# Kernel optimization log

Measured on AMD Instinct MI355X. Metric: run time of the kernel, lower is better.

## Reference

```python
"""Hybrid decoder block: parallel gated-branch token mixing (short gated conv + native sparse attention)
with T5 relative-position bias, DeepNorm post-LayerNorm, squared-ReLU MLP and Gemma-3n-style
per-layer input embeddings.

Inputs:
  x : (BATCH, SEQ, D_MODEL) float32 residual stream
  p : (DEPTH, BATCH, SEQ, PLE_DIM) float32 per-layer input embeddings
  plus per-layer weights stacked on a leading DEPTH axis and one shared relative-bias table.
Output: (BATCH, SEQ, D_MODEL).
"""
import math
import jax, jax.numpy as jnp
from jax import lax
import numpy as np

D_MODEL = 2048
BATCH = 1
SEQ = 16384
DEPTH = 1

CONV_CH = D_MODEL
CONV_K = 3
N_HEADS = 16
N_KV_HEADS = 4
GROUP = N_HEADS // N_KV_HEADS
HEAD_DIM = 128
CMP_LEN = 32
CMP_STRIDE = 16
CMP_HIDDEN = 2 * HEAD_DIM
SLC_LEN = 64
SLC_TOPN = 16
WINDOW = 512
Q_BLOCK = 128
D_FF = 4 * D_MODEL
PLE_DIM = 256
REL_BUCKETS = 32
REL_EXACT = REL_BUCKETS // 2
REL_MAX_DIST = 4096
LN_EPS = 1e-5
NEG_INF = -1e30
FORCE_SCORE = 1e9
DN_ALPHA = (2 * DEPTH) ** 0.25
DN_BETA = (8 * DEPTH) ** -0.25


def _in_sizes():
    kv = N_KV_HEADS * HEAD_DIM
    return [CONV_CH, CONV_CH, CONV_CH, N_HEADS * HEAD_DIM, kv, kv, kv, kv, kv, kv, N_HEADS * 3, D_MODEL, D_MODEL]


def _split_in(proj):
    offsets = [int(o) for o in np.cumsum(_in_sizes())[:-1]]
    return jnp.split(proj, offsets, axis=-1)


def _layer_norm(x, g, b):
    xf = x.astype(jnp.float32)
    mu = jnp.mean(xf, axis=-1, keepdims=True)
    var = jnp.mean(jnp.square(xf - mu), axis=-1, keepdims=True)
    y = (xf - mu) * lax.rsqrt(var + LN_EPS) * g.astype(jnp.float32) + b.astype(jnp.float32)
    return y.astype(x.dtype)


def _rel_bucket(dist):
    """T5 causal bucket of distance q_pos - k_pos (clamped at 0): 16 exact, 16 log-spaced up to REL_MAX_DIST."""
    n = jnp.maximum(dist, 0)
    nf = jnp.maximum(n, 1).astype(jnp.float32)
    large = REL_EXACT + (jnp.log(nf / REL_EXACT) / math.log(REL_MAX_DIST / REL_EXACT)
                         * (REL_BUCKETS - REL_EXACT)).astype(jnp.int32)
    large = jnp.minimum(large, REL_BUCKETS - 1)
    return jnp.where(n < REL_EXACT, n, large)


def _masked_softmax(s, mask):
    p = jax.nn.softmax(jnp.where(mask, s, NEG_INF), axis=-1)
    return jnp.where(mask, p, 0.0)


def _causal_dwconv(z, w):
    C = z.shape[-1]
    return lax.conv_general_dilated(z, w[:, None, :].astype(z.dtype), window_strides=(1,),
                                    padding=[(CONV_K - 1, 0)],
                                    dimension_numbers=('NWC', 'WIO', 'NWC'),
                                    feature_group_count=C)


def _compress(k, pe, w1, w2):
    """Overlapping blocks (len CMP_LEN, stride CMP_STRIDE) + intra-block position emb -> MLP -> one key per block."""
    B, T, Hk, Dh = k.shape
    n_cmp = (T - CMP_LEN) // CMP_STRIDE + 1
    idx = jnp.arange(n_cmp)[:, None] * CMP_STRIDE + jnp.arange(CMP_LEN)[None, :]
    blocks = k[:, idx] + pe[None, None, :, None, :]
    blocks = jnp.moveaxis(blocks, 3, 2).reshape(B, n_cmp, Hk, CMP_LEN * Dh)
    return jax.nn.gelu(blocks @ w1) @ w2


def _gather_rows(kv, pos):
    return jax.vmap(jax.vmap(lambda a, i: a[i]))(kv, pos)


def _nsa(q, k_c, v_c, k_s, v_s, k_w, v_w, gates, pe_k, w1_k, w2_k, pe_v, w1_v, w2_v, rel_bias):
    """q (B,T,Hk,G,Dh); k_*/v_* (B,T,Hk,Dh); gates (B,T,Hk,G,3) in (0,1). Returns (B,T,H*Dh)."""
    B, T = q.shape[0], q.shape[1]
    scale = HEAD_DIM ** -0.5
    n_q = T // Q_BLOCK
    n_slc = T // SLC_LEN
    n_sel = min(SLC_TOPN, n_slc)

    kc = _compress(k_c, pe_k, w1_k, w2_k)
    vc = _compress(v_c, pe_v, w1_v, w2_v)
    n_cmp = kc.shape[1]
    cmp_start = jnp.arange(n_cmp) * CMP_STRIDE
    cmp_end = cmp_start + CMP_LEN - 1
    sblk = jnp.arange(n_slc)
    overlap = ((cmp_start[:, None] < (sblk[None, :] + 1) * SLC_LEN)
               & (cmp_start[:, None] + CMP_LEN > sblk[None, :] * SLC_LEN)).astype(jnp.float32)

    ks_t = jnp.transpose(k_s, (0, 2, 1, 3))
    vs_t = jnp.transpose(v_s, (0, 2, 1, 3))
    kw_pad = jnp.pad(k_w, ((0, 0), (WINDOW, 0), (0, 0), (0, 0)))
    vw_pad = jnp.pad(v_w, ((0, 0), (WINDOW, 0), (0, 0), (0, 0)))
    table = rel_bias.astype(jnp.float32)
    table_hg = table.reshape(REL_BUCKETS, N_KV_HEADS, GROUP)

    def bias_dense(dist):
        bsel = table[_rel_bucket(dist)].reshape(dist.shape + (N_KV_HEADS, GROUP))
        return jnp.transpose(bsel, (2, 3, 0, 1))

    def block_fn(args):
        qb, gb, blk = args
        t = blk * Q_BLOCK + jnp.arange(Q_BLOCK)

        dist_c = t[:, None] - cmp_end[None, :]
        s = jnp.einsum('bqhgd,bchd->bhgqc', qb, kc).astype(jnp.float32) * scale + bias_dense(dist_c)
        p_cmp = _masked_softmax(s, dist_c >= 0)
        o_cmp = jnp.einsum('bhgqc,bchd->bqhgd', p_cmp.astype(vc.dtype), vc)

        imp = jnp.einsum('bhgqc,cs->bhqs', p_cmp, overlap)
        jt = (t // SLC_LEN)[:, None]
        forced = (sblk[None, :] == 0) | (sblk[None, :] == jt) | (sblk[None, :] == jt - 1)
        future = sblk[None, :] * SLC_LEN > t[:, None]
        imp = jnp.where(forced, FORCE_SCORE, jnp.where(future, -1.0, imp))
        _, sel = lax.top_k(imp, n_sel)
        pos = (sel[..., None] * SLC_LEN + jnp.arange(SLC_LEN)).reshape(B, N_KV_HEADS, Q_BLOCK, n_sel * SLC_LEN)

        ks = _gather_rows(ks_t, pos)
        vs = _gather_rows(vs_t, pos)
        dist_s = t[None, None, :, None] - pos
        bias_s = table_hg[_rel_bucket(dist_s), jnp.arange(N_KV_HEADS)[None, :, None, None]]
        bias_s = jnp.moveaxis(bias_s, -1, 2)
        s = jnp.einsum('bqhgd,bhqkd->bhgqk', qb, ks).astype(jnp.float32) * scale + bias_s
        p_s = _masked_softmax(s, (dist_s >= 0)[:, :, None])
        o_slc = jnp.einsum('bhgqk,bhqkd->bqhgd', p_s.astype(vs.dtype), vs)

        start = blk * Q_BLOCK
        kw = lax.dynamic_slice_in_dim(kw_pad, start, Q_BLOCK + WINDOW, axis=1)
        vw = lax.dynamic_slice_in_dim(vw_pad, start, Q_BLOCK + WINDOW, axis=1)
        kpos = start - WINDOW + jnp.arange(Q_BLOCK + WINDOW)
        dist_w = t[:, None] - kpos[None, :]
        mask_w = (dist_w >= 0) & (dist_w < WINDOW) & (kpos >= 0)[None, :]
        s = jnp.einsum('bqhgd,bkhd->bhgqk', qb, kw).astype(jnp.float32) * scale + bias_dense(dist_w)
        p_w = _masked_softmax(s, mask_w)
        o_win = jnp.einsum('bhgqk,bkhd->bqhgd', p_w.astype(vw.dtype), vw)

        return gb[..., 0:1] * o_cmp + gb[..., 1:2] * o_slc + gb[..., 2:3] * o_win

    q_blocks = jnp.moveaxis(q.reshape(B, n_q, Q_BLOCK, N_KV_HEADS, GROUP, HEAD_DIM), 1, 0)
    g_blocks = jnp.moveaxis(gates.reshape(B, n_q, Q_BLOCK, N_KV_HEADS, GROUP, 3), 1, 0)
    out = lax.map(block_fn, (q_blocks, g_blocks, jnp.arange(n_q)))
    return jnp.moveaxis(out, 0, 1).reshape(B, T, N_HEADS * HEAD_DIM)


def setup_inputs(seed: int = 0) -> dict:
    key = jax.random.key(seed)
    ks = jax.random.split(key, 24)
    f32 = jnp.float32
    n_in = sum(_in_sizes())
    kv_flat = CMP_LEN * HEAD_DIM

    def nrm(k, shape, scale):
        return jax.random.normal(k, shape, f32) * scale

    return {
        "x": nrm(ks[0], (BATCH, SEQ, D_MODEL), 1.0),
        "p": nrm(ks[1], (DEPTH, BATCH, SEQ, PLE_DIM), 1.0),
        "w_in": nrm(ks[2], (DEPTH, D_MODEL, n_in), D_MODEL ** -0.5),
        "conv_w": nrm(ks[3], (DEPTH, CONV_K, CONV_CH), CONV_K ** -0.5),
        "cmp_pe_k": nrm(ks[4], (DEPTH, CMP_LEN, HEAD_DIM), 0.1),
        "cmp_w1_k": nrm(ks[5], (DEPTH, kv_flat, CMP_HIDDEN), kv_flat ** -0.5),
        "cmp_w2_k": nrm(ks[6], (DEPTH, CMP_HIDDEN, HEAD_DIM), CMP_HIDDEN ** -0.5),
        "cmp_pe_v": nrm(ks[7], (DEPTH, CMP_LEN, HEAD_DIM), 0.1),
        "cmp_w1_v": nrm(ks[8], (DEPTH, kv_flat, CMP_HIDDEN), kv_flat ** -0.5),
        "cmp_w2_v": nrm(ks[9], (DEPTH, CMP_HIDDEN, HEAD_DIM), CMP_HIDDEN ** -0.5),
        "w_conv_out": nrm(ks[10], (DEPTH, CONV_CH, D_MODEL), CONV_CH ** -0.5),
        "w_attn_out": nrm(ks[11], (DEPTH, N_HEADS * HEAD_DIM, D_MODEL), (N_HEADS * HEAD_DIM) ** -0.5),
        "w_mix_out": nrm(ks[12], (DEPTH, D_MODEL, D_MODEL), DN_BETA * D_MODEL ** -0.5),
        "ln1_g": 1.0 + nrm(ks[13], (DEPTH, D_MODEL), 0.02),
        "ln1_b": nrm(ks[14], (DEPTH, D_MODEL), 0.02),
        "w_mlp_up": nrm(ks[15], (DEPTH, D_MODEL, D_FF), D_MODEL ** -0.5),
        "w_mlp_down": nrm(ks[16], (DEPTH, D_FF, D_MODEL), DN_BETA * D_FF ** -0.5),
        "w_ple": nrm(ks[17], (DEPTH, PLE_DIM, D_MODEL), DN_BETA * PLE_DIM ** -0.5),
        "w_ple_gate": nrm(ks[18], (DEPTH, D_MODEL, D_MODEL), D_MODEL ** -0.5),
        "ln2_g": 1.0 + nrm(ks[19], (DEPTH, D_MODEL), 0.02),
        "ln2_b": nrm(ks[20], (DEPTH, D_MODEL), 0.02),
        "rel_bias": nrm(ks[21], (REL_BUCKETS, N_HEADS), 0.5),
    }


def reference(x, p, w_in, conv_w, cmp_pe_k, cmp_w1_k, cmp_w2_k, cmp_pe_v, cmp_w1_v, cmp_w2_v,
              w_conv_out, w_attn_out, w_mix_out, ln1_g, ln1_b, w_mlp_up, w_mlp_down,
              w_ple, w_ple_gate, ln2_g, ln2_b, rel_bias):
    B, T, _ = x.shape
    for i in range(DEPTH):
        proj = x @ w_in[i]
        bg, cg, hx, q, k_c, v_c, k_s, v_s, k_w, v_w, ng, ma, mb = _split_in(proj)

        y_a = (bg * _causal_dwconv(cg * hx, conv_w[i])) @ w_conv_out[i]

        kv_shape = (B, T, N_KV_HEADS, HEAD_DIM)
        o_nsa = _nsa(q.reshape(B, T, N_KV_HEADS, GROUP, HEAD_DIM),
                     k_c.reshape(kv_shape), v_c.reshape(kv_shape),
                     k_s.reshape(kv_shape), v_s.reshape(kv_shape),
                     k_w.reshape(kv_shape), v_w.reshape(kv_shape),
                     jax.nn.sigmoid(ng).reshape(B, T, N_KV_HEADS, GROUP, 3),
                     cmp_pe_k[i], cmp_w1_k[i], cmp_w2_k[i], cmp_pe_v[i], cmp_w1_v[i], cmp_w2_v[i],
                     rel_bias)
        y_b = o_nsa @ w_attn_out[i]

        mixed = jax.nn.sigmoid(ma) * y_a + jax.nn.sigmoid(mb) * y_b
        x = _layer_norm(DN_ALPHA * x + mixed @ w_mix_out[i], ln1_g[i], ln1_b[i])

        h = jnp.square(jax.nn.relu(x @ w_mlp_up[i])) @ w_mlp_down[i]
        ple = (p[i] @ w_ple[i]) * jax.nn.sigmoid(x @ w_ple_gate[i])
        x = _layer_norm(DN_ALPHA * x + h + ple, ln2_g[i], ln2_b[i])
    return x
```

## Files before the change

### kernel.hip

```cpp
#include <hip/hip_runtime.h>
#include <hip/hip_cooperative_groups.h>
#include <cstdio>
#include <cstdint>
namespace cg = cooperative_groups;

#define LAS __attribute__((address_space(3)))
typedef unsigned short bf16_t;
typedef short bf16x8 __attribute__((ext_vector_type(8)));
typedef float f32x4 __attribute__((ext_vector_type(4)));
typedef float f32x2 __attribute__((ext_vector_type(2)));
typedef unsigned u32x4 __attribute__((ext_vector_type(4)));
typedef unsigned u32x2 __attribute__((ext_vector_type(2)));

#ifndef MK_PER_PHASE
#define MK_PER_PHASE 0
#endif

constexpr int T = 16384, D = 2048, NIN = 15408, FF = 8192, PLE = 256, HK = 4, HD = 128, NCMP = 1024;
constexpr float DN_ALPHA = 1.189207115002721f;
constexpr float LN_EPS = 1e-5f;
constexpr int NWAVES = 8;
constexpr int LDS_BYTES = 147456;

constexpr size_t MiB = 1u << 20;
constexpr size_t WS_BIASK = 0, WS_BIASV = 4096;
constexpr size_t WS_XB = 1 * MiB;
constexpr size_t WS_WTUP = 1 * MiB, WS_WTDOWN = 33 * MiB;
constexpr size_t WS_WTIN = 65 * MiB;
constexpr size_t WS_WTVT = 114 * MiB;
constexpr size_t WS_WTMB = 118 * MiB;
constexpr size_t WS_WTCONV = 65 * MiB, WS_WTATTN = 73 * MiB, WS_WTMIX = 81 * MiB, WS_WTGATE = 89 * MiB, WS_WTPLE = 97 * MiB, WS_PB = 98 * MiB;
constexpr size_t WS_W1K = 126 * MiB, WS_W1V = 128 * MiB;
constexpr size_t WS_HIDK = 130 * MiB, WS_HIDV = 132 * MiB;
constexpr size_t WS_KC = 134 * MiB, WS_VCT = 135 * MiB;
constexpr size_t WS_GATES = 136 * MiB;
constexpr size_t WS_BG = 140 * MiB;
constexpr size_t WS_X1B = 140 * MiB;
constexpr size_t WS_ZZ = 204 * MiB;
constexpr size_t WS_SMB = 204 * MiB, WS_H1 = 204 * MiB;
constexpr size_t WS_Q = 268 * MiB;
constexpr size_t WS_KCS = 332 * MiB, WS_VCS = 348 * MiB, WS_KS = 364 * MiB, WS_KW = 380 * MiB, WS_VST = 396 * MiB, WS_VWT = 412 * MiB;
constexpr size_t WS_SMA = 428 * MiB;
constexpr size_t WS_PRE1 = 300 * MiB, WS_PRE2 = 364 * MiB;
constexpr size_t WS_END = 492 * MiB;

typedef __bf16 bf16x2_t __attribute__((ext_vector_type(2)));
__device__ __forceinline__ unsigned cvt_pk_bf16(float lo, float hi) { f32x2 v = {lo, hi}; bf16x2_t b = __builtin_convertvector(v, bf16x2_t); return __builtin_bit_cast(unsigned, b); }
__device__ __forceinline__ float bf_lo(unsigned w) { return __uint_as_float(w << 16); }
__device__ __forceinline__ float bf_hi(unsigned w) { return __uint_as_float(w & 0xffff0000u); }
__device__ __forceinline__ float fast_sigmoid(float x) { return __builtin_amdgcn_rcpf(1.f + __expf(-x)); }
__device__ __forceinline__ u32x4 pack8(const f32x4& a, const f32x4& b) { u32x4 w; w.x = cvt_pk_bf16(a[0], a[1]); w.y = cvt_pk_bf16(a[2], a[3]); w.z = cvt_pk_bf16(b[0], b[1]); w.w = cvt_pk_bf16(b[2], b[3]); return w; }
__device__ __forceinline__ void unpack8(const u32x4& w, f32x4& a, f32x4& b) { a[0] = bf_lo(w.x); a[1] = bf_hi(w.x); a[2] = bf_lo(w.y); a[3] = bf_hi(w.y); b[0] = bf_lo(w.z); b[1] = bf_hi(w.z); b[2] = bf_lo(w.w); b[3] = bf_hi(w.w); }

namespace pg8 {
constexpr int BM = 256, BK = 64, HALF = 128, HTB = HALF * BK * 2, STAGE_BYTES = 8 * HTB, NXCD = 8, WGM = 8;
__host__ __device__ __forceinline__ int lds_byte(int r, int c) { const int st = (r >> 4) * 2 + (c >> 5), rr = r & 15, cc = c & 31, ob = rr * 64 + cc * 2; return st * 1024 + (ob ^ (((ob >> 9) & 1) << 5)); }
__host__ __device__ __forceinline__ void stage_rc(int b, int& R, int& C) { const int st = b / 1024, sb = b % 1024, swz = sb ^ (((sb >> 9) & 1) << 5); R = (st >> 1) * 16 + swz / 64; C = (st & 1) * 32 + (swz % 64) / 2; }
__host__ __device__ __forceinline__ int perm32(int rho) { const int n = rho >> 4, i = rho & 15; return 8 * (i >> 2) + 4 * n + (i & 3); }

struct Unit { int pm, pn; };
struct Gemm { const bf16_t* A; const bf16_t* Bt; int M, N, K, lda, ldb; };

struct StaticOrder {
    int nM, nN, nwg, G, c;
    __device__ void init(int M, int N, int G_, int c_) { nM = M / BM; nN = N / BM; nwg = nM * nN; G = G_; c = c_; }
    __device__ bool next(int i, Unit& u) const {
        const long L = (long)i * G + c; if (c < 0 || L >= nwg) return false;
        int wgid = (int)L; { const int q = nwg / NXCD, r = nwg % NXCD, xcd = wgid % NXCD, off = wgid / NXCD; wgid = (xcd < r ? xcd * (q + 1) : r * (q + 1) + (xcd - r) * q) + off; }
        const int nig = WGM * nN, gid = wgid / nig, fm = gid * WGM, gsz = (nM - fm) < WGM ? (nM - fm) : WGM;
        u.pm = fm + ((wgid % nig) % gsz); u.pn = (wgid % nig) / gsz; return true;
    }
};

template <class F> struct EpiGen {
    F f;
    __device__ __forceinline__ void operator()(const f32x4 (&acc)[2][2][4][2], const Unit& u, int wr, int wc, int fr, int fq) const {
        const int row0 = u.pm * BM + wr * 64 + fr, col0 = u.pn * BM + wc * 32 + 8 * fq;
#pragma unroll
        for (int ai = 0; ai < 2; ++ai)
#pragma unroll
            for (int m = 0; m < 4; ++m) {
                const int row = row0 + ai * HALF + m * 16;
#pragma unroll
                for (int bj = 0; bj < 2; ++bj) f(row, col0 + bj * HALF, acc[ai][bj][m][0], acc[ai][bj][m][1]);
            }
// ... 68 lines not shown
#pragma unroll
            for (int b = 0; b < 2; ++b)
#pragma unroll
                for (int m = 0; m < 4; ++m)
#pragma unroll
                    for (int n = 0; n < 2; ++n) acc[a][b][m][n] = (f32x4){0.f, 0.f, 0.f, 0.f};
        cur = nxt; cA = nA; cB = nB; ++ui;
        if (wr == 1) PG8_BAR;
    }
    PG8_WAIT_V(0);
    PG8_BAR;
#undef PG8_SA
#undef PG8_SB
#undef PG8_STAGE
#undef PG8_LDA
#undef PG8_LDB
#undef PG8_MMA
#undef PG8_WAIT_V
#undef PG8_WAIT_L
#undef PG8_BAR
#undef PG8_SCHED
}
}

struct FStoreBf16 {
    bf16_t* O; int ldc; int act;
    __device__ __forceinline__ void operator()(int row, int col, f32x4 a, f32x4 b) const {
        if (act == 1) { for (int i = 0; i < 4; ++i) { a[i] = fast_sigmoid(a[i]); b[i] = fast_sigmoid(b[i]); } }
        else if (act == 2) { for (int i = 0; i < 4; ++i) { float x = fmaxf(a[i], 0.f), y = fmaxf(b[i], 0.f); a[i] = x * x; b[i] = y * y; } }
        *(u32x4*)(O + (size_t)row * ldc + col) = pack8(a, b);
    }
};
struct FStoreVT {
    bf16_t* O;
    __device__ __forceinline__ void operator()(int row, int col, f32x4 a, f32x4 b) const {
        if (row < 512) { const int hk = row >> 7, d = row & 127; *(u32x4*)(O + (size_t)hk * ((size_t)T * 128) + ((size_t)(col >> 5) << 12) + (d >> 4) * 512 + (d & 15) * 32 + (col & 31)) = pack8(a, b); }
        else { const int hk = (row - 512) >> 7, d = row & 127; *(u32x4*)(O + (size_t)512 * T + (size_t)hk * ((size_t)T * 128) + ((size_t)(col >> 5) << 12) + (d >> 4) * 512 + (d & 15) * 32 + (col & 31)) = pack8(a, b); }
    }
};
struct FGeluBias {
    bf16_t* O; int ldc; const float* bias;
    __device__ __forceinline__ void operator()(int row, int col, f32x4 a, f32x4 b) const {
        const f32x4 b0 = *(const f32x4*)(bias + col), b1 = *(const f32x4*)(bias + col + 4);
        a = a + b0; b = b + b1;
        for (int i = 0; i < 4; ++i) {
            float x = a[i]; a[i] = x * __builtin_amdgcn_rcpf(1.f + __expf(-1.5957691216057308f * (x + 0.044715f * x * x * x)));
            float y = b[i]; b[i] = y * __builtin_amdgcn_rcpf(1.f + __expf(-1.5957691216057308f * (y + 0.044715f * y * y * y)));
        }
        *(u32x4*)(O + (size_t)row * ldc + col) = pack8(a, b);
    }
};
struct FMulInplace {
    bf16_t* O; int ldc;
    __device__ __forceinline__ void operator()(int row, int col, f32x4 a, f32x4 b) const {
        bf16_t* p = O + (size_t)row * ldc + col; f32x4 g0, g1; unpack8(*(const u32x4*)p, g0, g1);
        *(u32x4*)p = pack8(a * g0, b * g1);
    }
};
struct FMulAddInplace {
    bf16_t* O; const bf16_t* Y; int ldc;
    __device__ __forceinline__ void operator()(int row, int col, f32x4 a, f32x4 b) const {
        bf16_t* p = O + (size_t)row * ldc + col; f32x4 g0, g1, y0, y1; unpack8(*(const u32x4*)p, g0, g1); unpack8(*(const u32x4*)(Y + (size_t)row * ldc + col), y0, y1);
        *(u32x4*)p = pack8(a * g0 + y0, b * g1 + y1);
    }
};
struct FResidF32 {
    float* P; const float* X; int ldc;
    __device__ __forceinline__ void operator()(int row, int col, f32x4 a, f32x4 b) const {
        const size_t o = (size_t)row * ldc + col;
        const f32x4 x0 = *(const f32x4*)(X + o), x1 = *(const f32x4*)(X + o + 4);
        *(f32x4*)(P + o) = x0 * DN_ALPHA + a; *(f32x4*)(P + o + 4) = x1 * DN_ALPHA + b;
    }
};
struct FSigmoidF32 {
    float* P; int ldc;
    __device__ __forceinline__ void operator()(int row, int col, f32x4 a, f32x4 b) const {
        for (int i = 0; i < 4; ++i) { a[i] = fast_sigmoid(a[i]); b[i] = fast_sigmoid(b[i]); }
        const size_t o = (size_t)row * ldc + col; *(f32x4*)(P + o) = a; *(f32x4*)(P + o + 4) = b;
    }
};
struct FPle {
    float* P; const bf16_t* X; int ldc;
    __device__ __forceinline__ void operator()(int row, int col, f32x4 a, f32x4 b) const {
        const size_t o = (size_t)row * ldc + col; f32x4 x0, x1; unpack8(*(const u32x4*)(X + o), x0, x1);
        const f32x4 p0 = *(const f32x4*)(P + o), p1 = *(const f32x4*)(P + o + 4);
        *(f32x4*)(P + o) = a * p0 + x0 * DN_ALPHA; *(f32x4*)(P + o + 4) = b * p1 + x1 * DN_ALPHA;
    }
};
struct FAccF32 {
    float* P; int ldc;
    __device__ __forceinline__ void operator()(int row, int col, f32x4 a, f32x4 b) const {
        const size_t o = (size_t)row * ldc + col;
        *(f32x4*)(P + o) = *(const f32x4*)(P + o) + a; *(f32x4*)(P + o + 4) = *(const f32x4*)(P + o + 4) + b;
    }
};
struct EpiInProj {
    bf16_t *zz, *bg, *q, *kv, *sma; float* gates;
    __device__ __forceinline__ void operator()(const f32x4 (&acc)[2][2][4][2], const pg8::Unit& u, int wr, int wc, int fr, int fq) const {
        const int row0 = u.pm * 256 + wr * 64 + fr, cw = wc * 32 + 8 * fq; const int pn = u.pn;
        if (pn < 16) {
#pragma unroll
            for (int ai = 0; ai < 2; ++ai)
#pragma unroll
                for (int m = 0; m < 4; ++m) { const int row = row0 + ai * 128 + m * 16;
                    *(u32x4*)(zz + (size_t)row * D + pn * 128 + cw) = pack8(acc[ai][0][m][0] * acc[ai][1][m][0], acc[ai][0][m][1] * acc[ai][1][m][1]); }
        } else if (pn < 32) {
            bf16_t* O = (pn < 24) ? bg : q; const int c0 = ((pn - 16) & 7) * 256 + cw;
#pragma unroll
            for (int ai = 0; ai < 2; ++ai)
#pragma unroll
                for (int m = 0; m < 4; ++m) { const int row = row0 + ai * 128 + m * 16;
#pragma unroll
                    for (int bj = 0; bj < 2; ++bj) *(u32x4*)(O + (size_t)row * D + c0 + bj * 128) = pack8(acc[ai][bj][m][0], acc[ai][bj][m][1]); }
        } else if (pn < 40) {
            const int c0 = (pn - 32) * 256; const int b = c0 >> 9, h0 = (c0 & 511) >> 7;
            bf16_t* O = kv + (size_t)b * ((size_t)T * 512);
#pragma unroll
            for (int ai = 0; ai < 2; ++ai)
#pragma unroll
                for (int m = 0; m < 4; ++m) { const int row = row0 + ai * 128 + m * 16;
#pragma unroll
                    for (int bj = 0; bj < 2; ++bj) {
                        const size_t off = (b >= 2) ? (((size_t)(row >> 5) << 12) + ((row >> 2) & 1) * 2048 + (cw >> 5) * 512 + (4 * ((row & 31) >> 3) + (row & 3)) * 32 + (cw & 31))
                                                    : ((size_t)row * 128 + cw);
                        *(u32x4*)(O + (size_t)(h0 + bj) * ((size_t)T * 128) + off) = pack8(acc[ai][bj][m][0], acc[ai][bj][m][1]); } }
        } else if (pn < 48) {
            const int c0 = (pn - 40) * 256 + cw;
#pragma unroll
            for (int ai = 0; ai < 2; ++ai)
#pragma unroll
                for (int m = 0; m < 4; ++m) { const int row = row0 + ai * 128 + m * 16;
#pragma unroll
                    for (int bj = 0; bj < 2; ++bj) { f32x4 a = acc[ai][bj][m][0], b = acc[ai][bj][m][1];
                        for (int i = 0; i < 4; ++i) { a[i] = fast_sigmoid(a[i]); b[i] = fast_sigmoid(b[i]); }
                        *(u32x4*)(sma + (size_t)row * D + c0 + bj * 128) = pack8(a, b); } }
        } else {
            if (cw < 48) {
#pragma unroll
                for (int ai = 0; ai < 2; ++ai)
#pragma unroll
                    for (int m = 0; m < 4; ++m) { const int row = row0 + ai * 128 + m * 16; f32x4 a = acc[ai][0][m][0], b = acc[ai][0][m][1];
                        for (int i = 0; i < 4; ++i) { a[i] = fast_sigmoid(a[i]); b[i] = fast_sigmoid(b[i]); }
                        *(f32x4*)(gates + (size_t)row * 48 + cw) = a; *(f32x4*)(gates + (size_t)row * 48 + cw + 4) = b; }
            }
        }
    }
};

struct Args {
    const float* in[22]; float* out; unsigned char* ws; int ph_lo, ph_hi, G, pad;
};

struct Ctx { int tid, lane, wave, gw, NGW, gtid, NT; LAS unsigned char* lds; };

__device__ __forceinline__ void tr_item(const float* W, int ldw, int k0, int nsrc0, bf16_t* WT, int ldt, int drow0, LAS float* scr, int lane) {
#pragma unroll 8
    for (int i = 0; i < 32; ++i) { const int kk = 2 * i + (lane >> 5); scr[kk * 33 + (lane & 31)] = W[(size_t)(k0 + kk) * ldw + nsrc0 + (lane & 31)]; }
    asm volatile("s_waitcnt lgkmcnt(0)" ::: "memory");
// ... 73 lines not shown
        const int bk = rel_bucket(max(dist, 0));
        const float sv = (e < 4 ? sa[e & 3] : sb[e & 3]) * SC_LOG2E + tab[bk * 16 + hd16];
        s[e] = ok[e] ? sv : -1e30f;
    }
    float p[8];
    if (MODE != 1) {
        float mx = fmaxf(fmaxf(fmaxf(s[0], s[1]), fmaxf(s[2], s[3])), fmaxf(fmaxf(s[4], s[5]), fmaxf(s[6], s[7])));
        mx = fmaxf(mx, __shfl_xor(mx, 16)); mx = fmaxf(mx, __shfl_xor(mx, 32));
        const float mn = fmaxf(m, mx); const float alpha = __builtin_amdgcn_exp2f(m - mn); m = mn;
        float ps = 0.f;
#pragma unroll
        for (int e = 0; e < 8; ++e) { p[e] = ok[e] ? __builtin_amdgcn_exp2f(s[e] - mn) : 0.f; ps += p[e]; }
        lsum = lsum * alpha + ps;
        if (MODE != 0) {
#pragma unroll
            for (int dt = 0; dt < 8; ++dt) O[dt] = O[dt] * alpha;
        }
    } else {
#pragma unroll
        for (int e = 0; e < 8; ++e) p[e] = ok[e] ? __builtin_amdgcn_exp2f(s[e] - m) * inv_l : 0.f;
        const int G2 = (key0 >> 2) + 2 * g;
        atomicAdd((float*)(impq + G2), (p[0] + p[1]) + (p[2] + p[3]));
        atomicAdd((float*)(impq + G2 + 1), (p[3] + p[4]) + (p[5] + p[6]) + p[7]);
        atomicAdd((float*)(impq + G2 + 2), p[7]);
    }
    if (MODE != 0) {
        u32x4 pw; pw.x = cvt_pk_bf16(p[0], p[1]); pw.y = cvt_pk_bf16(p[2], p[3]); pw.z = cvt_pk_bf16(p[4], p[5]); pw.w = cvt_pk_bf16(p[6], p[7]);
        const bf16x8 pf = __builtin_bit_cast(bf16x8, pw);
#pragma unroll
        for (int dt = 0; dt < 8; ++dt) O[dt] = __builtin_amdgcn_mfma_f32_16x16x32_bf16(vf[dt], pf, O[dt], 0, 0, 0);
    }
}

constexpr int IMP_STRIDE = 264;
__device__ __forceinline__ void attention_phase(const Ctx& C, bf16_t* qo, const bf16_t* kc, const bf16_t* vcT, const bf16_t* ks, const bf16_t* vsT,
                                                const bf16_t* kw, const bf16_t* vwT, const float* gates, const float* rel_bias) {
    LAS float* tab = (LAS float*)C.lds;
    LAS float* imp = (LAS float*)(C.lds + 4096 + C.wave * 8192);
    LAS int* lst = (LAS int*)(C.lds + 4096 + C.wave * 8192 + 4 * IMP_STRIDE * 4);
    for (int i = C.tid; i < 512; i += NWAVES * 64) tab[i] = rel_bias[i] * 1.4426950408889634f;
    __syncthreads();
    const int lane = C.lane, fr = lane & 15, g = lane >> 4, qi = fr >> 2, hd = fr & 3;
    const int hk = (int)(blockIdx.x & 3), wl = (int)(blockIdx.x >> 2) * NWAVES + C.wave, nwl = C.NGW >> 2;
    for (int qg = wl; qg < T / 4; qg += nwl) {
        const int t0 = qg * 4, tq = t0 + qi, head = hk * 4 + hd, jt = t0 >> 6;
        bf16x8 qf[4];
        { const bf16_t* qp = qo + (size_t)tq * D + head * HD + 8 * g;
#pragma unroll
          for (int dc = 0; dc < 4; ++dc) qf[dc] = *(const bf16x8*)(qp + dc * 32); }
        const float g0 = gates[(size_t)tq * 48 + head * 3 + 0], g1 = gates[(size_t)tq * 48 + head * 3 + 1], g2 = gates[(size_t)tq * 48 + head * 3 + 2];
        f32x4 OA[8];
#pragma unroll
        for (int dt = 0; dt < 8; ++dt) OA[dt] = (f32x4){0.f, 0.f, 0.f, 0.f};
        f32x4 O[8];
        for (int i = lane; i < 4 * IMP_STRIDE; i += 64) imp[i] = 0.f;
        __builtin_amdgcn_wave_barrier(); asm volatile("s_waitcnt lgkmcnt(0)" ::: "memory");
        const bf16_t* Kc = kc + (size_t)hk * NCMP * HD; const bf16_t* Vc = vcT + (size_t)hk * HD * NCMP;
        const int ncv = (t0 + 3 >= 31) ? ((t0 + 3 - 31) >> 4) + 1 : 0;
        const int nst = (ncv + 31) >> 5;
        {
            float m = -1e30f, lsum = 0.f;
            for (int st = 0; st < nst; ++st) att_step<0>(Kc, Vc, NCMP, st * 32, tq, true, qf, m, lsum, O, 0.f, tab, hd + 0 * 16 + (hk * 4), imp + qi * IMP_STRIDE, g, fr);
            float l = lsum; l += __shfl_xor(l, 16); l += __shfl_xor(l, 32);
            const float inv = l > 0.f ? 1.f / l : 0.f;
#pragma unroll
            for (int dt = 0; dt < 8; ++dt) O[dt] = (f32x4){0.f, 0.f, 0.f, 0.f};
            for (int st = 0; st < nst; ++st) att_step<1>(Kc, Vc, NCMP, st * 32, tq, true, qf, m, lsum, O, inv, tab, hd + hk * 4, imp + qi * IMP_STRIDE, g, fr);
#pragma unroll
            for (int dt = 0; dt < 8; ++dt) OA[dt] = OA[dt] + O[dt] * g0;
        }
        __builtin_amdgcn_wave_barrier(); asm volatile("s_waitcnt lgkmcnt(0)" ::: "memory");
        int nlist = 0;
        const int ncand = jt - 2;
        if (ncand <= 13) {
            if (lane <= jt) lst[lane] = lane | (0xF << 16);
            nlist = jt + 1;
        } else {
            if (lane == 0) { lst[0] = 0 | (0xF << 16); lst[1] = (jt - 1) | (0xF << 16); lst[2] = jt | (0xF << 16); }
            nlist = 3;
            for (int qq = 0; qq < 4; ++qq) {
                float v[4];
#pragma unroll
                for (int k = 0; k < 4; ++k) { const int sblk = 4 * lane + k; const float x = imp[qq * IMP_STRIDE + sblk]; v[k] = (sblk >= 1 && sblk <= jt - 2) ? x : -1.f; }
                for (int r = 0; r < 13; ++r) {
                    float lm = fmaxf(fmaxf(v[0], v[1]), fmaxf(v[2], v[3]));
                    float wm = lm;
#pragma unroll
                    for (int o = 1; o < 64; o <<= 1) wm = fmaxf(wm, __shfl_xor(wm, o));
                    const unsigned long long bal = __ballot(lm == wm);
                    const int src = __ffsll((long long)bal) - 1;
                    if (lane == src) {
                        int k = (v[0] == wm) ? 0 : (v[1] == wm) ? 1 : (v[2] == wm) ? 2 : 3;
                        if (k == 0) v[0] = -2.f; else if (k == 1) v[1] = -2.f; else if (k == 2) v[2] = -2.f; else v[3] = -2.f;
                        lst[nlist + r] = (4 * lane + k) | ((1 << qq) << 16);
                    }
                }
                nlist += 13;
            }
        }
        __builtin_amdgcn_wave_barrier(); asm volatile("s_waitcnt lgkmcnt(0)" ::: "memory");
        {
            const bf16_t* Ks = ks + (size_t)hk * T * HD; const bf16_t* Vs = vsT + (size_t)hk * T * HD;
            float m = -1e30f, lsum = 0.f;
#pragma unroll
            for (int dt = 0; dt < 8; ++dt) O[dt] = (f32x4){0.f, 0.f, 0.f, 0.f};
            for (int i = 0; i < nlist; ++i) {
                const int ent = __builtin_amdgcn_readfirstlane(lst[i]);
                const int blk = ent & 0xffff; const bool colok = ((ent >> (16 + qi)) & 1) != 0;
                att_step<3>(Ks, Vs, 0, blk * 64, tq, colok, qf, m, lsum, O, 0.f, tab, hd + hk * 4, imp, g, fr);
                att_step<3>(Ks, Vs, 0, blk * 64 + 32, tq, colok, qf, m, lsum, O, 0.f, tab, hd + hk * 4, imp, g, fr);
            }
            float l = lsum; l += __shfl_xor(l, 16); l += __shfl_xor(l, 32);
            const float sc = (l > 0.f ? 1.f / l : 0.f) * g1;
#pragma unroll
            for (int dt = 0; dt < 8; ++dt) OA[dt] = OA[dt] + O[dt] * sc;
        }
        {
            const bf16_t* Kw = kw + (size_t)hk * T * HD; const bf16_t* Vw = vwT + (size_t)hk * HD * T;
            float m = -1e30f, lsum = 0.f;
#pragma unroll
            for (int dt = 0; dt < 8; ++dt) O[dt] = (f32x4){0.f, 0.f, 0.f, 0.f};
            const int kstart = max(0, t0 - 511) & ~31;
            for (int k0 = kstart; k0 <= t0 + 3; k0 += 32) att_step<2>(Kw, Vw, T, k0, tq, true, qf, m, lsum, O, 0.f, tab, hd + hk * 4, imp, g, fr);
            float l = lsum; l += __shfl_xor(l, 16); l += __shfl_xor(l, 32);
            const float sc = (l > 0.f ? 1.f / l : 0.f) * g2;
#pragma unroll
            for (int dt = 0; dt < 8; ++dt) OA[dt] = OA[dt] + O[dt] * sc;
        }
        { bf16_t* op = qo + (size_t)tq * D + head * HD + 4 * g;
#pragma unroll
          for (int dt = 0; dt < 8; ++dt) { u32x2 w; w.x = cvt_pk_bf16(OA[dt][0], OA[dt][1]); w.y = cvt_pk_bf16(OA[dt][2], OA[dt][3]); *(u32x2*)(op + dt * 16) = w; } }
        __builtin_amdgcn_wave_barrier(); asm volatile("s_waitcnt lgkmcnt(0)" ::: "memory");
    }
}

__global__ void __launch_bounds__(NWAVES * 64, 2) fwd_megakernel(Args args) {
    extern __shared__ __attribute__((aligned(16))) unsigned char lds_raw[];
    __builtin_assume(__builtin_amdgcn_workitem_id_y() == 0); __builtin_assume(__builtin_amdgcn_workitem_id_z() == 0);
    cg::grid_group grid = cg::this_grid();
    Ctx C; C.lds = (LAS unsigned char*)lds_raw; C.tid = threadIdx.x; C.lane = C.tid & 63; C.wave = __builtin_amdgcn_readfirstlane(C.tid >> 6);
    const int G = args.G, bx = blockIdx.x;
    C.gw = bx * NWAVES + C.wave; C.NGW = G * NWAVES; C.gtid = bx * (NWAVES * 64) + C.tid; C.NT = G * NWAVES * 64;
    unsigned char* ws = args.ws;
#define x_in (args.in[0])
#define pin (args.in[1])
#define w_in (args.in[2])
// ... 67 lines not shown
            __hip_atomic_fetch_add(gbar, 1u, __ATOMIC_RELAXED, __HIP_MEMORY_SCOPE_AGENT); \
            while (__hip_atomic_load(gbar, __ATOMIC_RELAXED, __HIP_MEMORY_SCOPE_AGENT) < (unsigned)(nbar * G)) __builtin_amdgcn_s_sleep(2); \
            __builtin_amdgcn_fence(__ATOMIC_ACQUIRE, "agent"); asm volatile("s_waitcnt vmcnt(0)" ::: "memory"); } \
        __syncthreads(); \
        __builtin_amdgcn_fence(__ATOMIC_ACQUIRE, "agent"); asm volatile("s_waitcnt vmcnt(0)" ::: "memory"); } } while (0)

    if (IN(0)) {
        cvt_job(C, x_in, XB, (size_t)T * D / 8);
        tr_job(C, w_in, D, NIN, 2048, 2048, WTIN, D, 0, 128, 256);
        tr_job(C, w_in, D, NIN, 4096, 2048, WTIN, D, 128, 128, 256);
        tr_job(C, w_in, D, NIN, 0, 2048, WTIN, D, 4096, 2048, 0);
        tr_job(C, w_in, D, NIN, 6144, 2048, WTIN, D, 6144, 2048, 0);
        tr_job(C, w_in, D, NIN, 8192, 512, WTIN, D, 8192, 512, 0);
        tr_job(C, w_in, D, NIN, 8704, 512, WTIN, D, 8704, 512, 0);
        tr_job(C, w_in, D, NIN, 9216, 512, WTIN, D, 9216, 512, 0);
        tr_job(C, w_in, D, NIN, 10240, 512, WTIN, D, 9728, 512, 0);
        tr_job(C, w_in, D, NIN, 11312, 2048, WTIN, D, 10240, 2048, 0);
        tr_job(C, w_in, D, NIN, 9728, 512, WTVT, D, 0, 512, 0);
        tr_job(C, w_in, D, NIN, 10752, 512, WTVT, D, 512, 512, 0);
        tr_job(C, w_in, D, NIN, 13360, 2048, WTMB, D, 0, 2048, 0);
        tr_job(C, w1_k, 4096, 256, 0, 256, W1K, 4096, 0, 256, 0);
        tr_job(C, w1_v, 4096, 256, 0, 256, W1V, 4096, 0, 256, 0);
        for (int i = C.gtid; i < 256 * D; i += C.NT) { const int r = i / D, k = i % D; const float v = (r < 48) ? w_in[(size_t)k * NIN + 11264 + r] : 0.f; WTIN[(size_t)(12288 + r) * D + k] = (bf16_t)(cvt_pk_bf16(v, 0.f) & 0xffff); }
        if (bx == G - 1) {
            const int n = C.tid & 255; const float* pe = (C.tid < 256) ? pe_k : pe_v; const float* w1 = (C.tid < 256) ? w1_k : w1_v; float s = 0.f;
            for (int j = 0; j < 4096; ++j) s += pe[j] * w1[(size_t)j * 256 + n];
            ((C.tid < 256) ? BIASK : BIASV)[n] = s;
        }
        asm volatile("s_waitcnt vmcnt(0) lgkmcnt(0)" ::: "memory"); __syncthreads();
    }
    SEAM(0);
    if (IN(1)) {
        { pg8::Gemm g{XB, WTIN, T, 12544, D, D, D}; pg8::StaticOrder S; S.init(T, 12544, G, bx);
          EpiInProj E{ZZ, BG, Q, KCS, SMA, GATES};
          pg8::gemm_phase(C.lds, g, S, E); }
        { pg8::Gemm g{WTVT, XB, 1024, T, D, D, D}; pg8::StaticOrder S; S.init(1024, T, G, (bx + 64) % G);
          pg8::EpiGen<FStoreVT> E{{VST}};
          pg8::gemm_phase(C.lds, g, S, E); }
    }
    SEAM(1);
    if (IN(2)) {
        if (bx < 32) {
            { pg8::Gemm g{KCS, W1K, 4096, 256, 4096, 2048, 4096}; pg8::StaticOrder S; S.init(4096, 256, G, bx < 16 ? bx : -1); S.G = 16;
              pg8::EpiGen<FGeluBias> E{{HIDK, 256, BIASK}}; pg8::gemm_phase(C.lds, g, S, E); }
            { pg8::Gemm g{VCS, W1V, 4096, 256, 4096, 2048, 4096}; pg8::StaticOrder S; S.init(4096, 256, G, (bx >= 16 && bx < 32) ? bx - 16 : -1); S.G = 16;
              pg8::EpiGen<FGeluBias> E{{HIDV, 256, BIASV}}; pg8::gemm_phase(C.lds, g, S, E); }
        } else
        for (size_t i = (size_t)(bx - 32) * (NWAVES * 64) + C.tid; i < (size_t)T * D / 8; i += (size_t)(G - 32) * (NWAVES * 64)) {
            const int t = (int)(i / (D / 8)), c8 = (int)(i % (D / 8)) * 8;
            f32x4 z0a, z0b, z1a = {0.f, 0.f, 0.f, 0.f}, z1b = z1a, z2a = z1a, z2b = z1a, ba, bb;
            unpack8(*(const u32x4*)(ZZ + (size_t)t * D + c8), z0a, z0b);
            if (t >= 1) unpack8(*(const u32x4*)(ZZ + (size_t)(t - 1) * D + c8), z1a, z1b);
            if (t >= 2) unpack8(*(const u32x4*)(ZZ + (size_t)(t - 2) * D + c8), z2a, z2b);
            unpack8(*(const u32x4*)(BG + (size_t)t * D + c8), ba, bb);
            const f32x4 w0a = *(const f32x4*)(conv_w + c8), w0b = *(const f32x4*)(conv_w + c8 + 4);
            const f32x4 w1a = *(const f32x4*)(conv_w + D + c8), w1b = *(const f32x4*)(conv_w + D + c8 + 4);
            const f32x4 w2a = *(const f32x4*)(conv_w + 2 * D + c8), w2b = *(const f32x4*)(conv_w + 2 * D + c8 + 4);
            const f32x4 ua = ba * (w0a * z2a + w1a * z1a + w2a * z0a), ub = bb * (w0b * z2b + w1b * z1b + w2b * z0b);
            *(u32x4*)(BG + (size_t)t * D + c8) = pack8(ua, ub);
        }
    }
    SEAM(2);
    if (IN(3)) {
        { pg8::Gemm g{XB, WTMB, T, D, D, D, D}; pg8::StaticOrder S; S.init(T, D, G, bx);
          pg8::EpiGen<FStoreBf16> E{{SMB, D, 1}}; pg8::gemm_phase(C.lds, g, S, E); }
    }
    SEAM(3);
    if (IN(4)) {
        for (int i = C.gtid; i < 4096 * HD; i += C.NT) {
            const int d = i & 127, row = i >> 7; const bf16_t* hp = HIDK + (size_t)row * 256; float s = 0.f;
            for (int j = 0; j < 256; j += 2) { const unsigned w = *(const unsigned*)(hp + j); s += bf_lo(w) * w2_k[(size_t)j * HD + d] + bf_hi(w) * w2_k[(size_t)(j + 1) * HD + d]; }
            { const int h = row >> 10, c = row & 1023; KC[(size_t)h * 131072 + ((size_t)(c >> 5) << 12) + ((c >> 2) & 1) * 2048 + (d >> 5) * 512 + (4 * ((c & 31) >> 3) + (c & 3)) * 32 + (d & 31)] = (bf16_t)(cvt_pk_bf16(s, 0.f) & 0xffff); }
        }
        for (int i = C.gtid; i < 4096 * HD; i += C.NT) {
            const int ii = i & 1023, d = (i >> 10) & 127, h = i >> 17; const bf16_t* hp = HIDV + (size_t)(h * 1024 + ii) * 256; float s = 0.f;
            for (int j = 0; j < 256; j += 2) { const unsigned w = *(const unsigned*)(hp + j); s += bf_lo(w) * w2_v[(size_t)j * HD + d] + bf_hi(w) * w2_v[(size_t)(j + 1) * HD + d]; }
            VCT[(size_t)h * 131072 + ((size_t)(ii >> 5) << 12) + (d >> 4) * 512 + (d & 15) * 32 + (ii & 31)] = (bf16_t)(cvt_pk_bf16(s, 0.f) & 0xffff);
        }
        tr_job(C, w_conv_out, D, D, 0, D, WTCONV, D, 0, D, 0);
        tr_job(C, w_attn_out, D, D, 0, D, WTATTN, D, 0, D, 0);
        tr_job(C, w_mix_out, D, D, 0, D, WTMIX, D, 0, D, 0);
        tr_job(C, w_ple_gate, D, D, 0, D, WTGATE, D, 0, D, 0);
        tr_job(C, w_ple, PLE, D, 0, D, WTPLE, PLE, 0, D, 0);
        tr_job(C, w_up, D, FF, 0, FF, WTUP, D, 0, FF, 0);
        tr_job(C, w_down, FF, D, 0, D, WTDOWN, FF, 0, D, 0);
        cvt_job(C, pin, PB, (size_t)T * PLE / 8);
        asm volatile("s_waitcnt vmcnt(0) lgkmcnt(0)" ::: "memory"); __syncthreads();
    }
    SEAM(4);
    if (IN(5)) {
        attention_phase(C, Q, KC, VCT, KS, VST, KW, VWT, GATES, rel_bias);
        asm volatile("s_waitcnt vmcnt(0) lgkmcnt(0)" ::: "memory"); __syncthreads();
    }
    SEAM(5);
    if (IN(6)) { pg8::Gemm g{BG, WTCONV, T, D, D, D, D}; pg8::StaticOrder S; S.init(T, D, G, bx); pg8::EpiGen<FMulInplace> E{{SMA, D}}; pg8::gemm_phase(C.lds, g, S, E); }
    SEAM(6);
    if (IN(7)) { pg8::Gemm g{Q, WTATTN, T, D, D, D, D}; pg8::StaticOrder S; S.init(T, D, G, bx); pg8::EpiGen<FMulAddInplace> E{{SMB, SMA, D}}; pg8::gemm_phase(C.lds, g, S, E); }
    SEAM(7);
    if (IN(8)) { pg8::Gemm g{SMB, WTMIX, T, D, D, D, D}; pg8::StaticOrder S; S.init(T, D, G, bx); pg8::EpiGen<FResidF32> E{{PRE1, x_in, D}}; pg8::gemm_phase(C.lds, g, S, E); }
    SEAM(8);
    if (IN(9)) ln_rows<true>(C, PRE1, ln1_g, ln1_b, X1B);
    SEAM(9);
    if (IN(10)) {
        { pg8::Gemm g{X1B, WTGATE, T, D, D, D, D}; pg8::StaticOrder S; S.init(T, D, G, bx); pg8::EpiGen<FSigmoidF32> E{{PRE2, D}}; pg8::gemm_phase(C.lds, g, S, E); }
        { pg8::Gemm g{X1B, WTUP, T / 2, FF, D, D, D}; pg8::StaticOrder S; S.init(T / 2, FF, G, bx); pg8::EpiGen<FStoreBf16> E{{H1, FF, 2}}; pg8::gemm_phase(C.lds, g, S, E); }
    }
    SEAM(10);
    if (IN(11)) { pg8::Gemm g{PB, WTPLE, T, D, PLE, PLE, PLE}; pg8::StaticOrder S; S.init(T, D, G, bx); pg8::EpiGen<FPle> E{{PRE2, X1B, D}}; pg8::gemm_phase(C.lds, g, S, E); }
    SEAM(11);
    if (IN(12)) { pg8::Gemm g{H1, WTDOWN, T / 2, D, FF, FF, FF}; pg8::StaticOrder S; S.init(T / 2, D, G, bx); pg8::EpiGen<FAccF32> E{{PRE2, D}}; pg8::gemm_phase(C.lds, g, S, E); }
    SEAM(12);
    if (IN(13)) { pg8::Gemm g{X1B + (size_t)(T / 2) * D, WTUP, T / 2, FF, D, D, D}; pg8::StaticOrder S; S.init(T / 2, FF, G, bx); pg8::EpiGen<FStoreBf16> E{{H1, FF, 2}}; pg8::gemm_phase(C.lds, g, S, E); }
    SEAM(13);
    if (IN(14)) { pg8::Gemm g{H1, WTDOWN, T / 2, D, FF, FF, FF}; pg8::StaticOrder S; S.init(T / 2, D, G, bx); pg8::EpiGen<FAccF32> E{{PRE2 + (size_t)(T / 2) * D, D}}; pg8::gemm_phase(C.lds, g, S, E); }
    SEAM(14);
    if (IN(15)) ln_rows<false>(C, PRE2, ln2_g, ln2_b, args.out);
#undef IN
#undef SEAM
}

extern "C" void kernel_launch(void* const* d_in, const int* in_sizes, int n_in, void* d_out, int out_size, void* d_ws, size_t ws_size, hipStream_t stream) {
    static int grid = 0;
    if (grid == 0) {
        if (n_in != 22 || ws_size < WS_END) { fprintf(stderr, "kernel_launch: need 22 inputs and >= %zu bytes of workspace (got %d, %zu)\n", (size_t)WS_END, n_in, ws_size); grid = -1; return; }
        int dev = 0, cus = 0, per_cu = 0;
        hipGetDevice(&dev); hipDeviceGetAttribute(&cus, hipDeviceAttributeMultiprocessorCount, dev);
        if (hipFuncSetAttribute((const void*)fwd_megakernel, hipFuncAttributeMaxDynamicSharedMemorySize, LDS_BYTES) != hipSuccess) { fprintf(stderr, "kernel_launch: hipFuncSetAttribute failed\n"); grid = -1; return; }
        if (hipOccupancyMaxActiveBlocksPerMultiprocessor(&per_cu, (const void*)fwd_megakernel, NWAVES * 64, LDS_BYTES) != hipSuccess || per_cu < 1) { fprintf(stderr, "kernel_launch: occupancy query says %d\n", per_cu); per_cu = 1; }
        (void)hipGetLastError();
        grid = cus * 1;
    }
    if (grid < 0) return;
    Args a{};
    for (int i = 0; i < 22; ++i) a.in[i] = (const float*)d_in[i];
    a.out = (float*)d_out; a.ws = (unsigned char*)d_ws; a.G = grid; a.pad = 0;
#if MK_PER_PHASE
    for (int ph = 0; ph < 16; ++ph) { a.ph_lo = ph; a.ph_hi = ph + 1; void* kargs[] = {&a};
        hipError_t e = hipLaunchCooperativeKernel((const void*)fwd_megakernel, dim3(grid), dim3(NWAVES * 64), kargs, LDS_BYTES, stream);
        if (e != hipSuccess) { fprintf(stderr, "kernel_launch: launch failed: %s\n", hipGetErrorString(e)); break; } }
#else
    (void)hipMemsetAsync((char*)d_ws + 16384, 0, 256, stream);
    a.ph_lo = 0; a.ph_hi = 16; void* kargs[] = {&a};
    hipError_t e = hipLaunchCooperativeKernel((const void*)fwd_megakernel, dim3(grid), dim3(NWAVES * 64), kargs, LDS_BYTES, stream);
    if (e != hipSuccess) fprintf(stderr, "kernel_launch: cooperative launch failed: %s (grid %d)\n", hipGetErrorString(e), grid);
#endif
}
```

Measured before the change: 6.130 ms.

## Run selected-block sparse attention in FP8 with double-buffered fragment prefetch

The input-projection and V-transpose epilogues now also write FP8 copies of the selection-branch keys and values into extra workspace. The selected-block attention loop uses FP8 MFMA (16x16x32) for both QK and PV, with Q converted to FP8 and probabilities scaled by 256 before quantisation. Key and value fragments for the next block are prefetched from global memory while the current one is computed. This halves the bytes read and raises matrix throughput in the selection branch, at the cost of FP8 precision loss and extra stores in the projection epilogues.

```diff
diff --git a/kernel.hip b/kernel.hip
--- a/kernel.hip
+++ b/kernel.hip
@@ -51,6 +51,12 @@
 __device__ __forceinline__ float fast_sigmoid(float x) { return __builtin_amdgcn_rcpf(1.f + __expf(-x)); }
 __device__ __forceinline__ u32x4 pack8(const f32x4& a, const f32x4& b) { u32x4 w; w.x = cvt_pk_bf16(a[0], a[1]); w.y = cvt_pk_bf16(a[2], a[3]); w.z = cvt_pk_bf16(b[0], b[1]); w.w = cvt_pk_bf16(b[2], b[3]); return w; }
 __device__ __forceinline__ void unpack8(const u32x4& w, f32x4& a, f32x4& b) { a[0] = bf_lo(w.x); a[1] = bf_hi(w.x); a[2] = bf_lo(w.y); a[3] = bf_hi(w.y); b[0] = bf_lo(w.z); b[1] = bf_hi(w.z); b[2] = bf_lo(w.w); b[3] = bf_hi(w.w); }
+
+__device__ __forceinline__ long pack8_fp8(float a0, float a1, float a2, float a3, float a4, float a5, float a6, float a7) {
+    int lo = __builtin_amdgcn_cvt_pk_fp8_f32(a0, a1, 0, false); lo = __builtin_amdgcn_cvt_pk_fp8_f32(a2, a3, lo, true);
+    int hi = __builtin_amdgcn_cvt_pk_fp8_f32(a4, a5, 0, false); hi = __builtin_amdgcn_cvt_pk_fp8_f32(a6, a7, hi, true);
+    return (long)(((unsigned long long)(unsigned)hi << 32) | (unsigned long long)(unsigned)lo);
+}
 
 namespace pg8 {
 constexpr int BM = 256, BK = 64, HALF = 128, HTB = HALF * BK * 2, STAGE_BYTES = 8 * HTB, NXCD = 8, WGM = 8;
@@ -185,9 +191,9 @@
     }
 };
 struct FStoreVT {
-    bf16_t* O;
-    __device__ __forceinline__ void operator()(int row, int col, f32x4 a, f32x4 b) const {
-        if (row < 512) { const int hk = row >> 7, d = row & 127; *(u32x4*)(O + (size_t)hk * ((size_t)T * 128) + ((size_t)(col >> 5) << 12) + (d >> 4) * 512 + (d & 15) * 32 + (col & 31)) = pack8(a, b); }
+    bf16_t* O; unsigned char* O8;
+    __device__ __forceinline__ void operator()(int row, int col, f32x4 a, f32x4 b) const {
+        if (row < 512) { const int hk = row >> 7, d = row & 127; *(long*)(O8 + (size_t)hk * ((size_t)T * 128) + ((size_t)(col >> 5) << 12) + (d >> 4) * 512 + (d & 15) * 32 + (col & 31)) = pack8_fp8(a[0], a[1], a[2], a[3], b[0], b[1], b[2], b[3]); *(u32x4*)(O + (size_t)hk * ((size_t)T * 128) + ((size_t)(col >> 5) << 12) + (d >> 4) * 512 + (d & 15) * 32 + (col & 31)) = pack8(a, b); }
         else { const int hk = (row - 512) >> 7, d = row & 127; *(u32x4*)(O + (size_t)512 * T + (size_t)hk * ((size_t)T * 128) + ((size_t)(col >> 5) << 12) + (d >> 4) * 512 + (d & 15) * 32 + (col & 31)) = pack8(a, b); }
     }
 };
@@ -248,7 +254,7 @@
     }
 };
 struct EpiInProj {
-    bf16_t *zz, *bg, *q, *kv, *sma; float* gates;
+    bf16_t *zz, *bg, *q, *kv, *sma; float* gates; unsigned char* ks8;
     __device__ __forceinline__ void operator()(const f32x4 (&acc)[2][2][4][2], const pg8::Unit& u, int wr, int wc, int fr, int fq) const {
         const int row0 = u.pm * 256 + wr * 64 + fr, cw = wc * 32 + 8 * fq; const int pn = u.pn;
         if (pn < 16) {
@@ -276,7 +282,8 @@
                     for (int bj = 0; bj < 2; ++bj) {
                         const size_t off = (b >= 2) ? (((size_t)(row >> 5) << 12) + ((row >> 2) & 1) * 2048 + (cw >> 5) * 512 + (4 * ((row & 31) >> 3) + (row & 3)) * 32 + (cw & 31))
                                                     : ((size_t)row * 128 + cw);
-                        *(u32x4*)(O + (size_t)(h0 + bj) * ((size_t)T * 128) + off) = pack8(acc[ai][bj][m][0], acc[ai][bj][m][1]); } }
+                        *(u32x4*)(O + (size_t)(h0 + bj) * ((size_t)T * 128) + off) = pack8(acc[ai][bj][m][0], acc[ai][bj][m][1]);
+                        if (b == 2) { const f32x4 a = acc[ai][bj][m][0], c2 = acc[ai][bj][m][1]; *(long*)(ks8 + (size_t)(h0 + bj) * ((size_t)T * 128) + off) = pack8_fp8(a[0], a[1], a[2], a[3], c2[0], c2[1], c2[2], c2[3]); } } }
         } else if (pn < 48) {
             const int c0 = (pn - 40) * 256 + cw;
 #pragma unroll
@@ -416,9 +423,45 @@
     }
 }
 
+struct Frag8 { long ka[4], kb[4], vf[8]; };
+__device__ __forceinline__ void load_frag8(Frag8& F, const unsigned char* __restrict__ K8, const unsigned char* __restrict__ V8T, int key0, int g, int fr) {
+    const unsigned char* kq = K8 + ((size_t)(key0 >> 5) << 12) + fr * 32 + 8 * g;
+#pragma unroll
+    for (int dc = 0; dc < 4; ++dc) { F.ka[dc] = *(const long*)(kq + dc * 512); F.kb[dc] = *(const long*)(kq + 2048 + dc * 512); }
+    const unsigned char* vq = V8T + ((size_t)(key0 >> 5) << 12) + fr * 32 + 8 * g;
+#pragma unroll
+    for (int dt = 0; dt < 8; ++dt) F.vf[dt] = *(const long*)(vq + dt * 512);
+}
+__device__ __forceinline__ void compute_fp8(const Frag8& F, int key0, int tq, bool colok, const long (&q8)[4], float& m, float& lsum, f32x4 (&O)[8], const LAS float* tab, int hd16, int g) {
+    f32x4 sa = {0.f, 0.f, 0.f, 0.f}, sb = {0.f, 0.f, 0.f, 0.f};
+#pragma unroll
+    for (int dc = 0; dc < 4; ++dc) { sa = __builtin_amdgcn_mfma_f32_16x16x32_fp8_fp8(F.ka[dc], q8[dc], sa, 0, 0, 0); sb = __builtin_amdgcn_mfma_f32_16x16x32_fp8_fp8(F.kb[dc], q8[dc], sb, 0, 0, 0); }
+    float s[8]; bool ok[8];
+#pragma unroll
+    for (int e = 0; e < 8; ++e) {
+        const int dist = tq - (key0 + 8 * g + e);
+        ok[e] = dist >= 0 && colok;
+        const int bk = rel_bucket(max(dist, 0));
+        const float sv = (e < 4 ? sa[e & 3] : sb[e & 3]) * SC_LOG2E + tab[bk * 16 + hd16];
+        s[e] = ok[e] ? sv : -1e30f;
+    }
+    float mx = fmaxf(fmaxf(fmaxf(s[0], s[1]), fmaxf(s[2], s[3])), fmaxf(fmaxf(s[4], s[5]), fmaxf(s[6], s[7])));
+    mx = fmaxf(mx, __shfl_xor(mx, 16)); mx = fmaxf(mx, __shfl_xor(mx, 32));
+    const float mn = fmaxf(m, mx); const float alpha = __builtin_amdgcn_exp2f(m - mn); m = mn;
+    float p[8]; float ps = 0.f;
+#pragma unroll
+    for (int e = 0; e < 8; ++e) { p[e] = ok[e] ? __builtin_amdgcn_exp2f(s[e] - mn) : 0.f; ps += p[e]; }
+    lsum = lsum * alpha + ps;
+#pragma unroll
+    for (int dt = 0; dt < 8; ++dt) O[dt] = O[dt] * alpha;
+    const long pf = pack8_fp8(p[0] * 256.f, p[1] * 256.f, p[2] * 256.f, p[3] * 256.f, p[4] * 256.f, p[5] * 256.f, p[6] * 256.f, p[7] * 256.f);
+#pragma unroll
+    for (int dt = 0; dt < 8; ++dt) O[dt] = __builtin_amdgcn_mfma_f32_16x16x32_fp8_fp8(F.vf[dt], pf, O[dt], 0, 0, 0);
+}
+
 constexpr int IMP_STRIDE = 264;
 __device__ __forceinline__ void attention_phase(const Ctx& C, bf16_t* qo, const bf16_t* kc, const bf16_t* vcT, const bf16_t* ks, const bf16_t* vsT,
-                                                const bf16_t* kw, const bf16_t* vwT, const float* gates, const float* rel_bias) {
+                                                const bf16_t* kw, const bf16_t* vwT, const float* gates, const float* rel_bias, const unsigned char* ks8, const unsigned char* vs8) {
     LAS float* tab = (LAS float*)C.lds;
     LAS float* imp = (LAS float*)(C.lds + 4096 + C.wave * 8192);
     LAS int* lst = (LAS int*)(C.lds + 4096 + C.wave * 8192 + 4 * IMP_STRIDE * 4);
@@ -484,18 +527,27 @@
         }
         __builtin_amdgcn_wave_barrier(); asm volatile("s_waitcnt lgkmcnt(0)" ::: "memory");
         {
-            const bf16_t* Ks = ks + (size_t)hk * T * HD; const bf16_t* Vs = vsT + (size_t)hk * T * HD;
+            const unsigned char* Ks8 = ks8 + (size_t)hk * T * HD; const unsigned char* Vs8 = vs8 + (size_t)hk * T * HD;
+            long q8[4];
+#pragma unroll
+            for (int dc = 0; dc < 4; ++dc) { const u32x4 w = __builtin_bit_cast(u32x4, qf[dc]); q8[dc] = pack8_fp8(bf_lo(w[0]), bf_hi(w[0]), bf_lo(w[1]), bf_hi(w[1]), bf_lo(w[2]), bf_hi(w[2]), bf_lo(w[3]), bf_hi(w[3])); }
             float m = -1e30f, lsum = 0.f;
 #pragma unroll
             for (int dt = 0; dt < 8; ++dt) O[dt] = (f32x4){0.f, 0.f, 0.f, 0.f};
+            Frag8 FA, FB;
+            int ent = __builtin_amdgcn_readfirstlane(lst[0]);
+            load_frag8(FA, Ks8, Vs8, (ent & 0xffff) * 64, g, fr);
             for (int i = 0; i < nlist; ++i) {
-                const int ent = __builtin_amdgcn_readfirstlane(lst[i]);
                 const int blk = ent & 0xffff; const bool colok = ((ent >> (16 + qi)) & 1) != 0;
-                att_step<3>(Ks, Vs, 0, blk * 64, tq, colok, qf, m, lsum, O, 0.f, tab, hd + hk * 4, imp, g, fr);
-                att_step<3>(Ks, Vs, 0, blk * 64 + 32, tq, colok, qf, m, lsum, O, 0.f, tab, hd + hk * 4, imp, g, fr);
+                load_frag8(FB, Ks8, Vs8, blk * 64 + 32, g, fr);
+                compute_fp8(FA, blk * 64, tq, colok, q8, m, lsum, O, tab, hd + hk * 4, g);
+                const int nent = __builtin_amdgcn_readfirstlane(lst[(i + 1 < nlist) ? i + 1 : i]);
+                load_frag8(FA, Ks8, Vs8, (nent & 0xffff) * 64, g, fr);
+                compute_fp8(FB, blk * 64 + 32, tq, colok, q8, m, lsum, O, tab, hd + hk * 4, g);
+                ent = nent;
             }
             float l = lsum; l += __shfl_xor(l, 16); l += __shfl_xor(l, 32);
-            const float sc = (l > 0.f ? 1.f / l : 0.f) * g1;
+            const float sc = (l > 0.f ? 1.f / l : 0.f) * g1 * (1.f / 256.f);
 #pragma unroll
             for (int dt = 0; dt < 8; ++dt) OA[dt] = OA[dt] + O[dt] * sc;
         }
@@ -629,10 +681,10 @@
     SEAM(0);
     if (IN(1)) {
         { pg8::Gemm g{XB, WTIN, T, 12544, D, D, D}; pg8::StaticOrder S; S.init(T, 12544, G, bx);
-          EpiInProj E{ZZ, BG, Q, KCS, SMA, GATES};
+          EpiInProj E{ZZ, BG, Q, KCS, SMA, GATES, ws + 492 * MiB};
           pg8::gemm_phase(C.lds, g, S, E); }
         { pg8::Gemm g{WTVT, XB, 1024, T, D, D, D}; pg8::StaticOrder S; S.init(1024, T, G, (bx + 64) % G);
-          pg8::EpiGen<FStoreVT> E{{VST}};
+          pg8::EpiGen<FStoreVT> E{{VST, ws + 500 * MiB}};
           pg8::gemm_phase(C.lds, g, S, E); }
     }
     SEAM(1);
@@ -686,7 +738,7 @@
     }
     SEAM(4);
     if (IN(5)) {
-        attention_phase(C, Q, KC, VCT, KS, VST, KW, VWT, GATES, rel_bias);
+        attention_phase(C, Q, KC, VCT, KS, VST, KW, VWT, GATES, rel_bias, ws + 492 * MiB, ws + 500 * MiB);
         asm volatile("s_waitcnt vmcnt(0) lgkmcnt(0)" ::: "memory"); __syncthreads();
     }
     SEAM(5);
@@ -719,7 +771,7 @@
 extern "C" void kernel_launch(void* const* d_in, const int* in_sizes, int n_in, void* d_out, int out_size, void* d_ws, size_t ws_size, hipStream_t stream) {
     static int grid = 0;
     if (grid == 0) {
-        if (n_in != 22 || ws_size < WS_END) { fprintf(stderr, "kernel_launch: need 22 inputs and >= %zu bytes of workspace (got %d, %zu)\n", (size_t)WS_END, n_in, ws_size); grid = -1; return; }
+        if (n_in != 22 || ws_size < 508 * MiB) { fprintf(stderr, "kernel_launch: need 22 inputs and >= %zu bytes of workspace (got %d, %zu)\n", (size_t)WS_END, n_in, ws_size); grid = -1; return; }
         int dev = 0, cus = 0, per_cu = 0;
         hipGetDevice(&dev); hipDeviceGetAttribute(&cus, hipDeviceAttributeMultiprocessorCount, dev);
         if (hipFuncSetAttribute((const void*)fwd_megakernel, hipFuncAttributeMaxDynamicSharedMemorySize, LDS_BYTES) != hipSuccess) { fprintf(stderr, "kernel_launch: hipFuncSetAttribute failed\n"); grid = -1; return; }
```

Measured after the change: 5.546 ms. -9.5%, faster.
